# Kernel optimization log

Hardware: AMD Instinct MI355X
Metric: run time of the kernel (lower is better)

## Reference

```python
import jax, jax.numpy as jnp
from jax import lax

D_MODEL = 1024
BATCH = 8
SEQ = 2048
DEPTH = 2
DEC_BATCH = 128
DEC_SEQ = 4
PAST_LEN = 16384

W_MIX = 512
N_BRANCH = 4
RG_BLOCKS = 8
RG_BLOCK = W_MIX // RG_BLOCKS
RG_CONV = 4
RG_C = 8.0
CONF_CONV = 31
POOL_WINDOWS = (2, 4, 8, 16)
POOL_GROUPS = len(POOL_WINDOWS)
POOL_GW = W_MIX // POOL_GROUPS
POOL_BUF = max(POOL_WINDOWS) - 1
SC_CONV = 3
D_FF = -(-8 * D_MODEL // (3 * 256)) * 256
IN_COLS = 8 * W_MIX + N_BRANCH * D_MODEL
ALPHA = (2 * DEPTH) ** 0.25
BETA = (8 * DEPTH) ** -0.25
LN_EPS = 1e-5


def layer_norm(x, g, b):
    xf = x.astype(jnp.float32)
    mu = jnp.mean(xf, axis=-1, keepdims=True)
    var = jnp.mean(jnp.square(xf - mu), axis=-1, keepdims=True)
    y = (xf - mu) * lax.rsqrt(var + LN_EPS) * g.astype(jnp.float32) + b.astype(jnp.float32)
    return y.astype(x.dtype)


def causal_dwconv(buf, x, w):
    xp = jnp.concatenate([buf.astype(x.dtype), x], axis=1)
    y = lax.conv_general_dilated(xp, w[:, None, :].astype(x.dtype), window_strides=(1,), padding="VALID",
                                 dimension_numbers=("NWC", "WIO", "NWC"), feature_group_count=x.shape[-1])
    return y, xp[:, -(w.shape[0] - 1):]


def rg_lru(x, h0, w_a, b_a, w_x, b_x, lam):
    bsz, t = x.shape[0], x.shape[1]
    xb = x.reshape(bsz, t, RG_BLOCKS, RG_BLOCK)
    r = jax.nn.sigmoid(jnp.einsum('btnc,ncd->btnd', xb, w_a).reshape(bsz, t, W_MIX) + b_a)
    i = jax.nn.sigmoid(jnp.einsum('btnc,ncd->btnd', xb, w_x).reshape(bsz, t, W_MIX) + b_x)
    log_a = -RG_C * r.astype(jnp.float32) * jax.nn.softplus(-lam.astype(jnp.float32))
    a = jnp.exp(log_a)
    mult = jnp.sqrt(-jnp.expm1(2.0 * log_a))
    b = mult * (i * x).astype(jnp.float32)
    b = b.at[:, 0].add(a[:, 0] * h0.astype(jnp.float32))

    def combine(left, right):
        return (left[0] * right[0], right[0] * left[1] + right[1])

    _, h = lax.associative_scan(combine, (a, b), axis=1)
    return h.astype(x.dtype), h[:, -1].astype(x.dtype)


def pool_mixer(buf, c, start, pool_w, pool_scale):
    bsz, t = c.shape[0], c.shape[1]
    p = jnp.concatenate([buf.astype(c.dtype), c], axis=1).astype(jnp.float32)
    cs = jnp.concatenate([jnp.zeros_like(p[:, :1]), jnp.cumsum(p, axis=1)], axis=1)
    pos = start + jnp.arange(t)
    outs = []
    for g, w in enumerate(POOL_WINDOWS):
        sl = slice(g * POOL_GW, (g + 1) * POOL_GW)
        hi = cs[:, POOL_BUF + 1:POOL_BUF + 1 + t, sl]
        lo = cs[:, POOL_BUF + 1 - w:POOL_BUF + 1 - w + t, sl]
        cnt = jnp.minimum(w, pos + 1).astype(jnp.float32)[None, :, None]
        outs.append((hi - lo) / cnt - p[:, POOL_BUF:, sl])
    m = jnp.concatenate(outs, axis=-1).astype(c.dtype).reshape(bsz, t, POOL_GROUPS, POOL_GW)
    y = jnp.einsum('btgc,gcd->btgd', m, pool_w).reshape(bsz, t, W_MIX) * pool_scale
    return y, p[:, -POOL_BUF:].astype(c.dtype)


def run_layer(x, h0, rg_buf, cf_buf, pool_buf, sc_buf, start,
              w_in, rg_conv_w, rg_conv_b, rg_w_a, rg_b_a, rg_w_x, rg_b_x, rg_lambda,
              cf_conv_w, cf_conv_b, cf_ln_g, cf_ln_b, pool_w, pool_scale, sc_conv_w,
              w_branch, w_out, ln1_g, ln1_b, w_ff_gate, w_ff_up, w_ff_down, ln2_g, ln2_b):
    z = x @ w_in
    a_x, a_gate, b_val, b_gate, c_in, d_b, d_c, d_h, gates = jnp.split(
        z, [W_MIX * k for k in range(1, 9)], axis=-1)
    a_conv, rg_buf_new = causal_dwconv(rg_buf, a_x, rg_conv_w)
    a_h, h_new = rg_lru(a_conv + rg_conv_b, h0, rg_w_a, rg_b_a, rg_w_x, rg_b_x, rg_lambda)
    y_a = a_h * jax.nn.gelu(a_gate)
    glu = b_val * jax.nn.sigmoid(b_gate)
    b_conv, cf_buf_new = causal_dwconv(cf_buf, glu, cf_conv_w)
    y_b = jax.nn.silu(layer_norm(b_conv + cf_conv_b, cf_ln_g, cf_ln_b))
    y_c, pool_buf_new = pool_mixer(pool_buf, c_in, start, pool_w, pool_scale)
    sc_conv, sc_buf_new = causal_dwconv(sc_buf, d_c * d_h, sc_conv_w)
    y_d = d_b * sc_conv
    gate_parts = jnp.split(gates, N_BRANCH, axis=-1)
    branches = (y_a, y_b, y_c, y_d)
    merged = jax.nn.sigmoid(gate_parts[0]) * (branches[0] @ w_branch[0])
    for n in range(1, N_BRANCH):
        merged = merged + jax.nn.sigmoid(gate_parts[n]) * (branches[n] @ w_branch[n])
    x = layer_norm(ALPHA * x + merged @ w_out, ln1_g, ln1_b)
    f = (jax.nn.silu(x @ w_ff_gate) * (x @ w_ff_up)) @ w_ff_down
    x = layer_norm(ALPHA * x + f, ln2_g, ln2_b)
    return x, h_new, rg_buf_new, cf_buf_new, pool_buf_new, sc_buf_new


def setup_inputs(seed: int = 0) -> dict:
    key = jax.random.key(seed)
    ks = iter(jax.random.split(key, 40))
    nrm = lambda shape, s: jax.random.normal(next(ks), shape, jnp.float32) * s
    u = jax.random.uniform(next(ks), (DEPTH, W_MIX), jnp.float32, 0.9, 0.999)
    a_base = u ** (1.0 / RG_C)
    rg_lambda = jnp.log(a_base) - jnp.log1p(-a_base)
    return {
        "x_prompt": nrm((BATCH, SEQ, D_MODEL), 1.0),
        "x_sample": nrm((DEC_BATCH, DEC_SEQ, D_MODEL), 1.0),
        "state_rglru_h": nrm((DEPTH, DEC_BATCH, W_MIX), 0.5),
        "state_rglru_conv": nrm((DEPTH, DEC_BATCH, RG_CONV - 1, W_MIX), 1.0),
        "state_conformer_conv": nrm((DEPTH, DEC_BATCH, CONF_CONV - 1, W_MIX), 0.5),
        "state_pool": nrm((DEPTH, DEC_BATCH, POOL_BUF, W_MIX), 1.0),
        "state_shortconv": nrm((DEPTH, DEC_BATCH, SC_CONV - 1, W_MIX), 1.0),
        "w_in": nrm((DEPTH, D_MODEL, IN_COLS), D_MODEL ** -0.5),
        "rg_conv_w": nrm((DEPTH, RG_CONV, W_MIX), RG_CONV ** -0.5),
        "rg_conv_b": nrm((DEPTH, W_MIX), 0.01),
        "rg_w_a": nrm((DEPTH, RG_BLOCKS, RG_BLOCK, RG_BLOCK), RG_BLOCK ** -0.5),
        "rg_b_a": nrm((DEPTH, W_MIX), 0.01),
        "rg_w_x": nrm((DEPTH, RG_BLOCKS, RG_BLOCK, RG_BLOCK), RG_BLOCK ** -0.5),
        "rg_b_x": nrm((DEPTH, W_MIX), 0.01),
        "rg_lambda": rg_lambda,
        "cf_conv_w": nrm((DEPTH, CONF_CONV, W_MIX), CONF_CONV ** -0.5),
        "cf_conv_b": nrm((DEPTH, W_MIX), 0.01),
        "cf_ln_g": 1.0 + nrm((DEPTH, W_MIX), 0.02),
        "cf_ln_b": nrm((DEPTH, W_MIX), 0.02),
        "pool_w": nrm((DEPTH, POOL_GROUPS, POOL_GW, POOL_GW), POOL_GW ** -0.5),
        "pool_scale": 1.0 + nrm((DEPTH, W_MIX), 0.1),
        "sc_conv_w": nrm((DEPTH, SC_CONV, W_MIX), SC_CONV ** -0.5),
        "w_branch": nrm((DEPTH, N_BRANCH, W_MIX, D_MODEL), BETA * W_MIX ** -0.5),
        "w_out": nrm((DEPTH, D_MODEL, D_MODEL), BETA * D_MODEL ** -0.5),
        "ln1_g": 1.0 + nrm((DEPTH, D_MODEL), 0.02),
        "ln1_b": nrm((DEPTH, D_MODEL), 0.02),
        "w_ff_gate": nrm((DEPTH, D_MODEL, D_FF), D_MODEL ** -0.5),
        "w_ff_up": nrm((DEPTH, D_MODEL, D_FF), D_MODEL ** -0.5),
        "w_ff_down": nrm((DEPTH, D_FF, D_MODEL), BETA * D_FF ** -0.5),
        "ln2_g": 1.0 + nrm((DEPTH, D_MODEL), 0.02),
        "ln2_b": nrm((DEPTH, D_MODEL), 0.02),
    }


def reference(x_prompt, x_sample, state_rglru_h, state_rglru_conv, state_conformer_conv, state_pool,
              state_shortconv, w_in, rg_conv_w, rg_conv_b, rg_w_a, rg_b_a, rg_w_x, rg_b_x, rg_lambda,
              cf_conv_w, cf_conv_b, cf_ln_g, cf_ln_b, pool_w, pool_scale, sc_conv_w, w_branch, w_out,
              ln1_g, ln1_b, w_ff_gate, w_ff_up, w_ff_down, ln2_g, ln2_b):
    weights = (w_in, rg_conv_w, rg_conv_b, rg_w_a, rg_b_a, rg_w_x, rg_b_x, rg_lambda,
               cf_conv_w, cf_conv_b, cf_ln_g, cf_ln_b, pool_w, pool_scale, sc_conv_w,
               w_branch, w_out, ln1_g, ln1_b, w_ff_gate, w_ff_up, w_ff_down, ln2_g, ln2_b)
    bp = x_prompt.shape[0]
    dt = x_prompt.dtype
    yp, ys = x_prompt, x_sample
    p_new = [[] for _ in range(5)]
    s_new = [[] for _ in range(5)]
    for l in range(DEPTH):
        wl = [w[l] for w in weights]
        zero_states = (jnp.zeros((bp, W_MIX), dt),
                       jnp.zeros((bp, RG_CONV - 1, W_MIX), dt),
                       jnp.zeros((bp, CONF_CONV - 1, W_MIX), dt),
                       jnp.zeros((bp, POOL_BUF, W_MIX), dt),
                       jnp.zeros((bp, SC_CONV - 1, W_MIX), dt))
        outp = run_layer(yp, *zero_states, 0, *wl)
        outs = run_layer(ys, state_rglru_h[l], state_rglru_conv[l], state_conformer_conv[l],
                         state_pool[l], state_shortconv[l], PAST_LEN, *wl)
        yp, ys = outp[0], outs[0]
        for k in range(5):
            p_new[k].append(outp[k + 1])
            s_new[k].append(outs[k + 1])
    p_h, p_rgc, p_cf, p_pool, p_sc = [jnp.stack(v, axis=0) for v in p_new]
    s_h, s_rgc, s_cf, s_pool, s_sc = [jnp.stack(v, axis=0) for v in s_new]
    return (yp, ys, p_h, p_rgc, p_cf, p_pool, p_sc, s_h, s_rgc, s_cf, s_pool, s_sc)
```

## Files before the change

kernel.hip:

```cpp
#include <hip/hip_runtime.h>
#include <cstdio>
#include <cstdint>

#ifndef PROBE_REP
#define PROBE_REP 0
#endif
#define NREP(k) (1 + ((PROBE_REP >> (k)) & 1))
#ifndef PROBE2
#define PROBE2 0
#endif
#define NREP2(j) (1 + ((PROBE2 >> (j)) & 1))
#ifndef MK_SPLIT
#define MK_SPLIT 0
#endif

constexpr int DM = 1024, WMIX = 512, NPB = 8, SEQ = 2048, NSB = 128, DSEQ = 4;
constexpr int MP = NPB * SEQ, MS = NSB * DSEQ, M = MP + MS;
constexpr int FF = 2816, INC = 8192, ZC = 3072, YC = 2048, GC = 4096;
constexpr float LN_EPS = 1e-5f, ALPHA = 1.41421356237f;
constexpr size_t O_Y = 0, O_PH = (size_t)M * DM, O_PRGC = O_PH + 8192, O_PCF = O_PRGC + 24576, O_PPOOL = O_PCF + 245760, O_PSC = O_PPOOL + 122880,
                 O_SH = O_PSC + 16384, O_SRGC = O_SH + 131072, O_SCF = O_SRGC + 393216, O_SPOOL = O_SCF + 3932160, O_SSC = O_SPOOL + 1966080, O_END = O_SSC + 262144;
static_assert(O_END == 24403968, "output map");

__device__ __forceinline__ int opqv(int v) { asm volatile("" : "+v"(v)); return v; }
__device__ __forceinline__ int lane_now() { int l; asm volatile("v_mbcnt_lo_u32_b32 %0, -1, 0\n\tv_mbcnt_hi_u32_b32 %0, -1, %0" : "=v"(l)); return l; }
__device__ __forceinline__ int opqs(int v) { asm volatile("" : "+s"(v)); return v; }
namespace pg8 {
#define PG8_LAS __attribute__((address_space(3)))
typedef unsigned short bf16_t;
typedef short bf16x8 __attribute__((ext_vector_type(8)));
typedef float f32x4 __attribute__((ext_vector_type(4)));
typedef float f32x2 __attribute__((ext_vector_type(2)));
typedef unsigned u32x4 __attribute__((ext_vector_type(4)));
typedef unsigned u32x2 __attribute__((ext_vector_type(2)));
typedef _Float16 f16x4 __attribute__((ext_vector_type(4)));
typedef _Float16 f16x8 __attribute__((ext_vector_type(8)));
constexpr int BM = 256, BK = 64, HALF = 128, HTB = HALF * BK * 2, STAGE_BYTES = 8 * HTB, NXCD = 8, WGM = 8;

__host__ __device__ __forceinline__ int lds_byte(int r, int c) { const int st = (r >> 4) * 2 + (c >> 5), rr = r & 15, cc = c & 31, ob = rr * 64 + cc * 2; return st * 1024 + (ob ^ (((ob >> 9) & 1) << 5)); }
__host__ __device__ __forceinline__ void stage_rc(int b, int& R, int& C) { const int st = b / 1024, sb = b % 1024, swz = sb ^ (((sb >> 9) & 1) << 5); R = (st >> 1) * 16 + swz / 64; C = (st & 1) * 32 + (swz % 64) / 2; }
__host__ __device__ __forceinline__ int perm32(int rho) { const int n = rho >> 4, i = rho & 15; return 8 * (i >> 2) + 4 * n + (i & 3); }

struct Unit { int pm, pn, nt, mode, aux; long offA, offB; };
struct Gemm { const bf16_t* A; const bf16_t* Bt; int lda, ldb; };

enum { SK_PLAIN = 0, SK_P3 = 1, SK_P4 = 2, SK_P6 = 3 };
struct UnitOrder {
    int kind, nN, nwgP, nS, ntP, G, c; long offA_s; const unsigned* ready = nullptr; unsigned need = 0;
    __device__ __forceinline__ void init(int kind_, int N_, int K_, int G_, int c_, long offA_s_, bool prompt = true, bool sample = true) { kind = kind_; nN = N_ / BM; nwgP = prompt ? 64 * nN : 0; ntP = K_ / BK; G = G_; c = c_; offA_s = offA_s_;
        nS = !sample ? 0 : kind_ == SK_PLAIN ? 2 * nN : kind_ == SK_P3 ? 32 : kind_ == SK_P4 ? 128 : 88; }
    __device__ __forceinline__ bool next(int i, Unit& u, const Gemm& g) const {
        const long L = (long)i * G + c; const long ra = (long)BM * g.lda * 2, rb = (long)BM * g.ldb * 2;
        if (L < nwgP) {
            int wgid = (int)L; { const int q = nwgP / NXCD, xcd = wgid % NXCD, off = wgid / NXCD; wgid = xcd * q + off; }
            const int nig = WGM * nN; u.pm = (wgid / nig) * WGM + ((wgid % nig) % WGM); u.pn = (wgid % nig) / WGM;
            u.nt = ntP; u.mode = 0; u.aux = 0; u.offA = u.pm * ra; u.offB = u.pn * rb; return true; }
        const int s = (int)(L - nwgP); if (s >= nS) return false;
        if (kind == SK_PLAIN) { u.pm = 64 + (s & 1); u.pn = s >> 1; u.nt = ntP; u.mode = 0; u.aux = 0; u.offA = u.pm * ra; u.offB = u.pn * rb; }
        else if (kind == SK_P3) { const int n = s & 3, tile = s >> 2; u.pm = 64 + (tile & 1); u.pn = tile >> 1; u.nt = 8; u.mode = 1; u.aux = n; u.offA = u.pm * ra + 1024 * n; u.offB = u.pn * rb + 1024 * n; }
        else if (kind == SK_P4) { const int ch = s & 15, tile = s >> 4, n = ch >> 2, kin = (ch & 3) * 256; u.pm = 64 + (tile & 1); u.pn = tile >> 1; u.nt = 4; u.mode = 1; u.aux = ch;
            u.offA = offA_s + ((long)(n * 512 + (u.pm - 64) * 256) * 1024 + kin) * 2; u.offB = u.pn * rb + kin * 2; }
        else { const int ch = s % 11, tile = s / 11; u.pm = 64 + (tile & 1); u.pn = tile >> 1; u.nt = 4; u.mode = 1; u.aux = ch; u.offA = u.pm * ra + 512 * ch; u.offB = u.pn * rb + 512 * ch; }
        return true;
    }
    __device__ __forceinline__ void a_ready(const Unit& u, int wid) const {
        if (ready == nullptr || u.pm < 64) return;
        if (wid == 0) { unsigned spins = 0;
            while ((unsigned)__builtin_amdgcn_readfirstlane(__hip_atomic_load(ready, __ATOMIC_RELAXED, __HIP_MEMORY_SCOPE_AGENT)) < need) { __builtin_amdgcn_s_sleep(2); if (++spins > (1u << 20)) break; }
            __builtin_amdgcn_fence(__ATOMIC_ACQUIRE, "agent");
            asm volatile("s_waitcnt vmcnt(0)" ::: "memory"); }
        asm volatile("" ::: "memory"); __builtin_amdgcn_s_barrier(); asm volatile("" ::: "memory");
    }
};

__device__ __forceinline__ unsigned cvt_pk_bf16(float lo, float hi) { unsigned r; asm volatile("v_cvt_pk_bf16_f32 %0, %1, %2" : "=v"(r) : "v"(lo), "v"(hi)); return r; }
__device__ __forceinline__ float sigmoidf_fast(float x) { return __builtin_amdgcn_rcpf(1.0f + __builtin_amdgcn_exp2f(-1.44269504089f * x)); }
__device__ __forceinline__ float gelu_tanh(float x) { const float t = x * x, y = x * fmaf(t, -0.10294324f, -2.3022082f); return x * __builtin_amdgcn_rcpf(1.0f + __builtin_amdgcn_exp2f(y)); }

__device__ __forceinline__ void acc_zero(f32x4 (&acc)[2][2][4][2]) {
#pragma unroll
    for (int a = 0; a < 2; ++a)
#pragma unroll
        for (int b = 0; b < 2; ++b)
#pragma unroll
            for (int m = 0; m < 4; ++m)
#pragma unroll
                for (int n = 0; n < 2; ++n) acc[a][b][m][n] = (f32x4){0.f, 0.f, 0.f, 0.f};
}
__device__ __forceinline__ float* state_ptr(float* out, int R, int keep, int layer, size_t p_off, size_t s_off) {
    if (R < MP) { const int b = R >> 11, j = (R & 2047) - (2048 - keep); return j < 0 ? nullptr : out + p_off + (size_t)((layer * 8 + b) * keep + j) * 512; }
    const int s = (R - MP) >> 2, j = (R & 3) + keep - 4; return j < 0 ? nullptr : out + s_off + (size_t)((layer * 128 + s) * keep + j) * 512;
}

struct EpiMix {
// ... 128 lines not shown
        if (lane < 32) {
            const f32x2 a = P[row * 4 + 0], b = P[row * 4 + 1], c = P[row * 4 + 2], d = P[row * 4 + 3];
            const float mt = (a.x + b.x + c.x + d.x) * 0.25f;
            const float da = a.x - mt, db = b.x - mt, dc = c.x - mt, dd = d.x - mt;
            const float m2 = (a.y + b.y) + (c.y + d.y) + 64.0f * ((da * da + db * db) + (dc * dc + dd * dd));
            unsigned long long* slot = (unsigned long long*)xbuf + ((size_t)(u.pm * BM + row) * 4 + u.pn);
            __hip_atomic_store(slot, ((unsigned long long)__float_as_uint(m2) << 32) | __float_as_uint(mt), __ATOMIC_RELAXED, __HIP_MEMORY_SCOPE_AGENT);
        }
        asm volatile("s_waitcnt vmcnt(0)" ::: "memory");
        if (lane == 0) __hip_atomic_fetch_add(cnt + 64 * u.pm, 1u, __ATOMIC_RELAXED, __HIP_MEMORY_SCOPE_AGENT);
        if (wid == 0) {
            unsigned spins = 0;
            while ((unsigned)__builtin_amdgcn_readfirstlane(__hip_atomic_load(cnt + 64 * u.pm, __ATOMIC_RELAXED, __HIP_MEMORY_SCOPE_AGENT)) < 32u) { __builtin_amdgcn_s_sleep(2); if (++spins > (1u << 20)) break; }
            __builtin_amdgcn_fence(__ATOMIC_ACQUIRE, "agent");
        }
        asm volatile("s_waitcnt vmcnt(0) lgkmcnt(0)" ::: "memory"); __builtin_amdgcn_s_barrier(); asm volatile("" ::: "memory");
        if (lane < 32) {
            const unsigned long long* slot = (const unsigned long long*)xbuf + (size_t)(u.pm * BM + row) * 4; float mt[4], m2[4]; float ms = 0.f;
#pragma unroll
            for (int t = 0; t < 4; ++t) { const unsigned long long w = __hip_atomic_load(slot + t, __ATOMIC_RELAXED, __HIP_MEMORY_SCOPE_AGENT); mt[t] = __uint_as_float((unsigned)w); m2[t] = __uint_as_float((unsigned)(w >> 32)); ms += mt[t]; }
            const float mean = ms * 0.25f; float q = 0.f;
#pragma unroll
            for (int t = 0; t < 4; ++t) { const float dm = mt[t] - mean; q += m2[t] + 256.0f * dm * dm; }
            S[row] = (f32x2){mean, __builtin_amdgcn_rsqf(q * (1.0f / 1024.0f) + LN_EPS)};
        }
        asm volatile("s_waitcnt lgkmcnt(0)" ::: "memory"); __builtin_amdgcn_s_barrier(); asm volatile("" ::: "memory");
    }
};
struct EpiRes {
    static constexpr bool PERM = false, MIDK = false;
    __device__ __forceinline__ void init(f32x4 (&acc)[2][2][4][2], const Unit& u, int wr, int wc) const {
        if (u.mode) { acc_zero(acc); return; }
        const int lane_ = lane_now(), fr = lane_ & 15, fq = lane_ >> 4;
        const float* bp0 = baseP + (size_t)(u.pm * BM + wr * 64 + fr) * DM + 256 * u.pn + wc * 32 + 4 * fq;
#pragma unroll
        for (int ai = 0; ai < 2; ++ai)
#pragma unroll
            for (int m = 0; m < 4; ++m)
#pragma unroll
                for (int bj = 0; bj < 2; ++bj)
#pragma unroll
                    for (int n = 0; n < 2; ++n) acc[ai][bj][m][n] = *(const f32x4*)(bp0 + (size_t)(ai * HALF + m * 16) * DM + bj * HALF + n * 16) * ALPHA;
    }
    const float* baseP; float* out; bf16_t* xb; const float* lng; const float* lnb; float* slab; PanelStats st; PG8_LAS unsigned char* xlds; int wid;
    __device__ __forceinline__ void midk(f32x4 (&)[2][2][4][2], const Unit&, int, int, int, int, int) const {}
    __device__ __forceinline__ void operator()(f32x4 (&acc)[2][2][4][2], const Unit& u, int wr, int wc, int fr_, int fq_) const {
        const int lane_ = lane_now(), fr = lane_ & 15, fq = lane_ >> 4; (void)fr_; (void)fq_;
        const int row0 = u.pm * BM + wr * 64 + fr, c0 = 256 * u.pn + wc * 32 + 4 * fq;
        if (u.mode) {
#pragma unroll
            for (int ai = 0; ai < 2; ++ai)
#pragma unroll
                for (int m = 0; m < 4; ++m) { float* op = slab + ((size_t)u.aux * 512 + (row0 - MP) + ai * HALF + m * 16) * DM + c0;
#pragma unroll
                    for (int bj = 0; bj < 2; ++bj)
#pragma unroll
                        for (int n = 0; n < 2; ++n) *(f32x4*)(op + bj * HALF + n * 16) = acc[ai][bj][m][n]; }
            return; }
        st.run(acc, u, wr, wc, xlds, wid);
        const PG8_LAS f32x2* S = (const PG8_LAS f32x2*)(xlds + 8192);
#pragma unroll
        for (int bj = 0; bj < 2; ++bj)
#pragma unroll
            for (int n = 0; n < 2; ++n) { const int cc = c0 + bj * HALF + n * 16; const f32x4 gv = *(const f32x4*)(lng + cc), bv = *(const f32x4*)(lnb + cc);
#pragma unroll
                for (int ai = 0; ai < 2; ++ai)
#pragma unroll
                    for (int m = 0; m < 4; ++m) { const int r = ai * HALF + wr * 64 + m * 16 + fr; const f32x2 sr = S[r]; const size_t off = (size_t)(u.pm * BM + r) * DM + cc;
                        const f32x4 o = (acc[ai][bj][m][n] - sr.x) * sr.y * gv + bv; *(f32x4*)(out + off) = o;
                        if (xb) { u32x2 w; w.x = cvt_pk_bf16(o[0], o[1]); w.y = cvt_pk_bf16(o[2], o[3]); *(u32x2*)(xb + off) = w; }
                        if (m & 1) asm volatile("" ::: "memory"); } }
    }
};

struct EpiSwi {
    static constexpr bool PERM = true, MIDK = false;
    __device__ __forceinline__ void init(f32x4 (&acc)[2][2][4][2], const Unit&, int, int) const { acc_zero(acc); }
    bf16_t* H;
    __device__ __forceinline__ void midk(f32x4 (&)[2][2][4][2], const Unit&, int, int, int, int, int) const {}
    __device__ __forceinline__ void operator()(f32x4 (&acc)[2][2][4][2], const Unit& u, int wr, int wc, int fr_, int fq_) const {
        const int lane_ = lane_now(), fr = lane_ & 15, fq = lane_ >> 4; (void)fr_; (void)fq_;
        const int row0 = u.pm * BM + wr * 64 + fr, c0 = 128 * u.pn + wc * 32 + 8 * fq;
#pragma unroll
        for (int ai = 0; ai < 2; ++ai)
#pragma unroll
            for (int m = 0; m < 4; ++m) { bf16_t* rowp = H + (size_t)(row0 + ai * HALF + m * 16) * FF + c0;
                const f32x4 g0 = acc[ai][0][m][0], g1 = acc[ai][0][m][1], u0 = acc[ai][1][m][0], u1 = acc[ai][1][m][1]; f32x4 v0, v1;
#pragma unroll
                for (int i = 0; i < 4; ++i) { v0[i] = g0[i] * sigmoidf_fast(g0[i]) * u0[i]; v1[i] = g1[i] * sigmoidf_fast(g1[i]) * u1[i]; }
                u32x4 w; w.x = cvt_pk_bf16(v0[0], v0[1]); w.y = cvt_pk_bf16(v0[2], v0[3]); w.z = cvt_pk_bf16(v1[0], v1[1]); w.w = cvt_pk_bf16(v1[2], v1[3]);
                *(u32x4*)rowp = w; }
    }
};

template <class Epi, class Sched, bool ALIGN_EPI>
__device__ __forceinline__ void gemm_phase(PG8_LAS unsigned char* lds, const Gemm g, const Sched& S, const Epi& E, int wave_id) {
    const int wid = opqs(wave_id), lane = lane_now(), tid = wid * 64 + lane, wr = wid >> 2, wc = wid & 3, fr = lane & 15, fq = lane >> 4;
    unsigned voffA[2], voffB[2];
#pragma unroll
    for (int i = 0; i < 2; ++i) { int R, C; stage_rc(tid * 16 + i * 8192, R, C); const int Rb = Epi::PERM ? ((R & ~31) + perm32(R & 31)) : R;
        voffA[i] = (unsigned)(R * g.lda + C) * 2u; voffB[i] = (unsigned)(Rb * g.ldb + C) * 2u; }
    const size_t kstep = (size_t)(BK * 2);
    const size_t hstepA = (size_t)HALF * g.lda * 2, hstepB = (size_t)HALF * g.ldb * 2;
    const unsigned ldsw = (unsigned)wid * 1024u;
    const int aoff = lds_byte(wr * 64 + fr, fq * 8), boff = lds_byte(wc * 32 + fr, fq * 8);
#define PG8_SA(b, h) (((b) * 2 + (h)) * HTB)
#define PG8_SB(b, h) ((4 + (b) * 2 + (h)) * HTB)
#define PG8_STAGE(bufoff, gbase, voff) do { _Pragma("unroll") for (int _i = 0; _i < 2; ++_i) \
        __builtin_amdgcn_global_load_lds((const unsigned*)((const char*)(gbase) + (voff)[_i]), (PG8_LAS unsigned*)(lds + (bufoff) + ldsw + _i * 8192), 16, 0, 0); } while (0)
#define PG8_LDA(dst, b, h) do { _Pragma("unroll") for (int m = 0; m < 4; ++m) _Pragma("unroll") for (int k = 0; k < 2; ++k) dst[m][k] = *(const PG8_LAS bf16x8*)(lds + PG8_SA(b, h) + aoff + m * 2048 + k * 1024); } while (0)
#define PG8_LDB(dst, b, h) do { _Pragma("unroll") for (int n = 0; n < 2; ++n) _Pragma("unroll") for (int k = 0; k < 2; ++k) dst[n][k] = *(const PG8_LAS bf16x8*)(lds + PG8_SB(b, h) + boff + n * 2048 + k * 1024); } while (0)
#define PG8_MMA(ai, bj, At, Bt) do { __builtin_amdgcn_s_setprio(1); _Pragma("unroll") for (int m = 0; m < 4; ++m) _Pragma("unroll") for (int n = 0; n < 2; ++n) _Pragma("unroll") for (int k = 0; k < 2; ++k) \
        acc[ai][bj][m][n] = __builtin_amdgcn_mfma_f32_16x16x32_bf16(Bt[n][k], At[m][k], acc[ai][bj][m][n], 0, 0, 0); __builtin_amdgcn_s_setprio(0); } while (0)
#define PG8_WAIT_V(n) asm volatile("s_waitcnt vmcnt(" #n ")" ::: "memory")
#define PG8_WAIT_L(n) asm volatile("s_waitcnt lgkmcnt(" #n ")" ::: "memory")
#define PG8_BAR __builtin_amdgcn_s_barrier()
#define PG8_SCHED __builtin_amdgcn_sched_barrier(0)
    Unit cur, nxt; int ui = 0;
    if (!S.next(0, cur, g)) return;
    f32x4 acc[2][2][4][2];
    E.init(acc, cur, wr, wc);
    bf16x8 At[4][2], B0[2][2], B1[2][2];
    const char* cA = (const char*)g.A + cur.offA; const char* cB = (const char*)g.Bt + cur.offB;
    PG8_STAGE(PG8_SB(0, 0), cB, voffB); PG8_STAGE(PG8_SB(0, 1), cB + hstepB, voffB); PG8_STAGE(PG8_SA(0, 0), cA, voffA); PG8_STAGE(PG8_SA(0, 1), cA + hstepA, voffA);
    if (wr == 1) PG8_BAR;
    PG8_WAIT_V(2); PG8_BAR;
    PG8_STAGE(PG8_SB(1, 0), cB + kstep, voffB); PG8_STAGE(PG8_SA(1, 0), cA + kstep, voffA); PG8_STAGE(PG8_SB(1, 1), cB + hstepB + kstep, voffB);
    PG8_WAIT_V(6); PG8_BAR;
    for (;;) {
        const bool has_next = S.next(ui + 1, nxt, g);
        const char* nA = has_next ? (const char*)g.A + nxt.offA : cA; const char* nB = has_next ? (const char*)g.Bt + nxt.offB : cB;
        const int nt = cur.nt, TSEG = Epi::MIDK ? 8 : nt;
        for (int t0 = 0; t0 < nt; t0 += TSEG) {
        if constexpr (Epi::MIDK) { if (t0 != 0) { PG8_SCHED; E.midk(acc, cur, t0 / TSEG - 1, wr, wc, 0, 0); PG8_SCHED; } }
#pragma unroll 1
        for (int t = t0; t < t0 + TSEG; t += 2) {
            const bool last = (t == nt - 2);
            if (last && has_next) S.a_ready(nxt, wid);
            const char* a1 = cA + (size_t)(t + 1) * kstep;
            const char* a2 = last ? nA : cA + (size_t)(t + 2) * kstep; const char* b2 = last ? nB : cB + (size_t)(t + 2) * kstep;
            const char* a3 = a2 + kstep; const char* b3 = b2 + kstep;
            PG8_LDB(B0, 0, 0); PG8_LDB(B1, 0, 1); PG8_SCHED; PG8_LDA(At, 0, 0); PG8_STAGE(PG8_SA(1, 1), a1 + hstepA, voffA);
            PG8_WAIT_V(8); PG8_WAIT_L(0); PG8_BAR; PG8_MMA(0, 0, At, B0); PG8_MMA(0, 1, At, B1); PG8_BAR; PG8_SCHED;
            PG8_LDA(At, 0, 1); PG8_STAGE(PG8_SB(0, 0), b2, voffB); PG8_STAGE(PG8_SB(0, 1), b2 + hstepB, voffB); PG8_STAGE(PG8_SA(0, 0), a2, voffA);
            PG8_WAIT_V(8); PG8_WAIT_L(0); PG8_BAR; PG8_MMA(1, 0, At, B0); PG8_MMA(1, 1, At, B1); PG8_BAR; PG8_SCHED;
            PG8_LDB(B0, 1, 0); PG8_LDB(B1, 1, 1); PG8_SCHED; PG8_LDA(At, 1, 0); PG8_STAGE(PG8_SA(0, 1), a2 + hstepA, voffA);
            PG8_WAIT_V(8); PG8_WAIT_L(0); PG8_BAR; PG8_MMA(0, 0, At, B0); PG8_MMA(0, 1, At, B1); PG8_BAR; PG8_SCHED;
            PG8_LDA(At, 1, 1); PG8_STAGE(PG8_SB(1, 0), b3, voffB); PG8_STAGE(PG8_SB(1, 1), b3 + hstepB, voffB); PG8_STAGE(PG8_SA(1, 0), a3, voffA);
            PG8_WAIT_V(8); PG8_WAIT_L(0); PG8_BAR; PG8_MMA(1, 0, At, B0); PG8_MMA(1, 1, At, B1); PG8_BAR; PG8_SCHED;
        }
        }
        if constexpr (ALIGN_EPI) { if (wr == 0) PG8_BAR; }
        E(acc, cur, wr, wc, 0, 0);
        if (!has_next) break;
        cur = nxt; cA = nA; cB = nB; ++ui;
        E.init(acc, cur, wr, wc);
        if constexpr (ALIGN_EPI) { if (wr == 1) PG8_BAR; }
    }
    PG8_WAIT_V(0);
    if constexpr (!ALIGN_EPI) { if (wr == 0) PG8_BAR; }
    PG8_BAR;
#undef PG8_SA
#undef PG8_SB
#undef PG8_STAGE
// ... 509 lines not shown
    for (int r = 0; r < 4; ++r) { const int k = 15 + r;
        const float s2 = pb[k] + pb[k - 1], s4 = s2 + pb[k - 2] + pb[k - 3], s8 = s4 + (pb[k - 4] + pb[k - 5]) + (pb[k - 6] + pb[k - 7]);
        float s16 = s8;
#pragma unroll
        for (int j = 8; j < 16; ++j) s16 += pb[k - j];
        const float mv = (gsel == 0 ? s2 * 0.5f : gsel == 1 ? s4 * 0.25f : gsel == 2 ? s8 * 0.125f : s16 * 0.0625f) - pb[k];
        (Yr + (size_t)r * YC + 1024)[ch] = f2bf(mv); }
#pragma unroll
    for (int r = 0; r < 4; ++r) (Yr + (size_t)r * YC + 1536)[ch] = f2bf(dbv[r] * (w0 * u[r] + w1 * u[r + 1] + w2 * u[r + 2]));
    __syncthreads();
    if (F.wave < 4) ln_silu_row(obuf + F.wave * 512, F.in[I_CFG] + layer * 512, F.in[I_CFBB] + layer * 512, Yr + (size_t)F.wave * YC + 512, F.lane);
}

struct Args { const float* in[31]; float* out; unsigned char* ws; int ph_lo, ph_hi; };
__global__ void __launch_bounds__(NWAVES * 64, 2) hybrid_fwd(Args args) {
    extern __shared__ __attribute__((aligned(16))) unsigned char lds[];
    Frame F;
    F.lds = (LAS unsigned char*)lds;
    F.MISC = (volatile LAS unsigned*)(F.lds + MISC_OFF);
    const int wave0 = __builtin_amdgcn_readfirstlane((int)threadIdx.x >> 6);
    F.lane = lane_now(); F.wave = wave0; F.tid = F.wave * 64 + F.lane;
    F.G = gridDim.x; F.bid = blockIdx.x;
    F.ws = args.ws; F.out = args.out; F.ctl = (gu32*)(args.ws + WS_CTL);
    F.in = args.in;
    for (int u = F.tid; u < (LDS_BYTES - LDSCTL_OFF) / 4; u += NWAVES * 64) ((LAS unsigned*)(F.lds + LDSCTL_OFF))[u] = 0u;
    __syncthreads();
    XcdBarrier bar; bar.bar = (unsigned*)(F.ctl + CW_BAR); bar.x = 0; bar.st = nullptr;
    if (!MK_SPLIT) bar = xcd_barrier_post((unsigned*)(F.ctl + CW_BAR), F.MISC + 8);
    const int lo = args.ph_lo, hi = args.ph_hi;
#define IN(k) (lo <= (k) && (k) < hi)
#define REFRESH() do { F.lane = lane_now(); F.wave = opqs(wave0); F.tid = F.wave * 64 + F.lane; F.bid = opqs((int)blockIdx.x); } while (0)
#define SEAM(k) do { if (IN(k) && IN((k) + 1)) xcd_barrier(bar); } while (0)
    bf16* WA = (bf16*)(F.ws + WS_WA); bf16* XB = (bf16*)(F.ws + WS_XB); bf16* Y = (bf16*)(F.ws + WS_Y); bf16* Zm = (bf16*)(F.ws + WS_ZG); _Float16* Gb = (_Float16*)(F.ws + WS_ZG);
    bf16* Hb = (bf16*)(F.ws + WS_ZG); bf16* Bt3 = (bf16*)(F.ws + WS_BT3); bf16* Bt4 = (bf16*)(F.ws + WS_BT4); bf16* Bt5 = (bf16*)(F.ws + WS_BT5); bf16* Bt6 = (bf16*)(F.ws + WS_BT6);

    if (IN(0)) { REFRESH(); convert_matrix<RM_WIN>(F, F.in[I_WIN], DM, INC, WA, DM, 0, 0, F.bid * NWAVES + F.wave, F.G * NWAVES, 0, 0, F.G == 256 ? 128 : 0); REFRESH(); x_to_bf16(F, XB); }
    SEAM(0);

    const bool fast = F.G == 256;
    for (int l = 0; l < 2; ++l) {
        const int pb = 1 + 9 * l;
        if (IN(pb + 0)) for (int rep = 0; rep < NREP(0); ++rep) { if (rep) xcd_barrier(bar);
            if (fast && l == 1 && rep == 0) { REFRESH();
                ln_rows(F, F.out, F.out, F.in[I_LN2G], F.in[I_LN2B], XB, F.out + (size_t)MP * DM, (const float*)(F.ws + WS_SLAB), 11, 32); publish_ready(F, F.ctl + CW_RDY + 64 * 1); }
            pg8::Gemm g{XB, WA, DM, DM}; pg8::UnitOrder S; S.init(pg8::SK_PLAIN, 4096, DM, F.G, F.bid, 0); pg8::EpiMix E{Zm, F.out, l};
            if (fast && l == 1) { S.ready = (const unsigned*)(F.ctl + CW_RDY + 64 * 1); S.need = (unsigned)F.G; }
            pg8::gemm_phase<pg8::EpiMix, pg8::UnitOrder, true>(F.lds + RING_OFF, g, S, E, wave0);
            if (F.G == 256 && F.bid >= 32) {
                REFRESH(); const int gw = (F.bid - 32) * NWAVES + F.wave, NGW = 224 * NWAVES; const float* wbr = F.in[I_WBR] + (size_t)l * 4 * 512 * 1024;
                convert_matrix<RM_ID>(F, wbr, 512, 1024, Bt3, 2048, 0, 0, gw, NGW, 0);
                convert_matrix<RM_ID>(F, wbr + (size_t)512 * 1024, 512, 1024, Bt3, 2048, 512, 0, gw, NGW, 256);
                convert_matrix<RM_ID>(F, wbr + (size_t)3 * 512 * 1024, 512, 1024, Bt3, 2048, 1536, 0, gw, NGW, 512);
                convert_matrix<RM_ID>(F, F.in[I_WOUT] + (size_t)l * DM * DM, DM, DM, Bt4, DM, 0, 0, gw, NGW, 768);
                REFRESH(); compose_pool(F, l, Bt3, gw, NGW, 1280);
                REFRESH(); convert_matrix<RM_WIN>(F, F.in[I_WIN] + (size_t)l * DM * INC, DM, INC, WA, DM, 0, 0, gw, NGW, 0, 128, 128); } }
        SEAM(pb + 0);
        if (IN(pb + 1)) for (int rep = 0; rep < NREP(1); ++rep) { if (rep) xcd_barrier(bar);
            __syncthreads(); REFRESH();
            for (int r2 = 0; r2 < NREP2(0); ++r2) for (int it = F.bid; it < 256; it += F.G) { a_prompt_item(F, l, it, Zm, Y); __syncthreads(); }
            REFRESH();
            for (int r2 = 0; r2 < NREP2(1); ++r2) for (int it = (F.bid + 128) % F.G; it < 128; it += F.G) a_sample_task(F, l, 8 * it + F.wave, Zm, Y);
            __syncthreads(); REFRESH();
            const bool rebal = F.G == 256, gemm_wg = rebal && F.bid >= 128 && F.bid < 160;
            for (int r2 = 0; r2 < NREP2(2); ++r2) { if (!gemm_wg) for (int it = F.bid; it < 256; it += F.G) { b_prompt_item(F, l, it, Zm, Y); __syncthreads(); }
                if (rebal && F.bid >= 160 && F.bid < 192) { b_prompt_item(F, l, F.bid - 32, Zm, Y); __syncthreads(); } }
            REFRESH();
            for (int r2 = 0; r2 < NREP2(3); ++r2) { if (!gemm_wg) for (int it = F.bid; it < 256; it += F.G) { cd_prompt_item(F, l, it, Zm, Y); __syncthreads(); }
                if (rebal && F.bid >= 192 && F.bid < 224) { cd_prompt_item(F, l, F.bid - 64, Zm, Y); __syncthreads(); } }
            REFRESH();
            for (int r2 = 0; r2 < NREP2(4); ++r2) for (int it = F.bid; it < 128; it += F.G) { s_sample_item(F, l, it, Zm, Y); __syncthreads(); }
            if (F.G == 256 && F.bid >= 128 && F.bid < 160) {
                pg8::Gemm g{XB, WA + (size_t)4096 * DM, DM, DM}; pg8::UnitOrder S; S.init(pg8::SK_PLAIN, 4096, DM, 32, F.bid - 128, 0, false, true); pg8::EpiGate E{Gb};
                pg8::gemm_phase<pg8::EpiGate, pg8::UnitOrder, true>(F.lds + RING_OFF, g, S, E, wave0); }
            REFRESH();
            const float* wbr = F.in[I_WBR] + (size_t)l * 4 * 512 * 1024;
            if (F.G != 256) { const int gw = F.bid * NWAVES + F.wave, NGW = F.G * NWAVES;
                convert_matrix<RM_ID>(F, wbr, 512, 1024, Bt3, 2048, 0, 0, gw, NGW); convert_matrix<RM_ID>(F, wbr + (size_t)512 * 1024, 512, 1024, Bt3, 2048, 512, 0, gw, NGW);
                convert_matrix<RM_ID>(F, wbr + (size_t)3 * 512 * 1024, 512, 1024, Bt3, 2048, 1536, 0, gw, NGW); convert_matrix<RM_ID>(F, F.in[I_WOUT] + (size_t)l * DM * DM, DM, DM, Bt4, DM, 0, 0, gw, NGW);
                REFRESH(); compose_pool(F, l, Bt3, gw, NGW); }
        }
        SEAM(pb + 1);
        if (IN(pb + 2)) for (int rep = 0; rep < NREP(2); ++rep) { if (rep) xcd_barrier(bar); pg8::Gemm g{XB, WA + (size_t)4096 * DM, DM, DM}; pg8::UnitOrder S; S.init(pg8::SK_PLAIN, 4096, DM, F.G, F.bid, 0, true, F.G != 256); pg8::EpiGate E{Gb};
            pg8::gemm_phase<pg8::EpiGate, pg8::UnitOrder, true>(F.lds + RING_OFF, g, S, E, wave0); }
        SEAM(pb + 2);
        if (IN(pb + 3)) for (int rep = 0; rep < NREP(3); ++rep) { if (rep) xcd_barrier(bar); pg8::Gemm g{Y, Bt3, 2048, 2048}; pg8::UnitOrder S; S.init(pg8::SK_P3, DM, 2048, F.G, F.bid, 0); pg8::EpiMerge E{Gb, XB, (bf16*)(F.ws + WS_MB4S)};
            pg8::gemm_phase<pg8::EpiMerge, pg8::UnitOrder, true>(F.lds + RING_OFF, g, S, E, wave0);
            if (F.G == 256 && F.bid >= 32 && rep + 1 == NREP(3)) {
                REFRESH(); const int gw = (F.bid - 32) * NWAVES + F.wave, NGW = 224 * NWAVES;
                convert_matrix<RM_GU>(F, F.in[I_WG] + (size_t)l * DM * FF, DM, FF, Bt5, DM, 0, 0, gw, NGW, 0);
                convert_matrix<RM_GU>(F, F.in[I_WU] + (size_t)l * DM * FF, DM, FF, Bt5, DM, 0, 128, gw, NGW, 1408); } }
        SEAM(pb + 3);
        if (IN(pb + 4)) for (int rep = 0; rep < 1; ++rep) { pg8::Gemm g{XB, Bt4, DM, DM}; pg8::UnitOrder S; S.init(pg8::SK_P4, DM, DM, F.G, F.bid, (long)(WS_MB4S - WS_XB));
            pg8::EpiRes E{l == 0 ? F.in[I_XP] : F.out, F.out, XB, F.in[I_LN1G] + l * DM, F.in[I_LN1B] + l * DM, (float*)(F.ws + WS_SLAB),
                          pg8::PanelStats{(unsigned*)(F.ws + WS_XCH + (size_t)(2 * l) * 512 * 1024), (unsigned*)(F.ctl + CW_SEAM + (2 * l) * SEAM_BANK)}, F.lds + XLDS_OFF, wave0};
            pg8::gemm_phase<pg8::EpiRes, pg8::UnitOrder, true>(F.lds + RING_OFF, g, S, E, wave0);
}
        SEAM(pb + 4);
        if (IN(pb + 5) && !fast) for (int rep = 0; rep < NREP(5); ++rep) { if (rep) xcd_barrier(bar);
            REFRESH();
            ln_rows(F, F.out, rep + 1 < NREP(5) ? (float*)(F.ws + WS_Y) : F.out, F.in[I_LN1G] + l * DM, F.in[I_LN1B] + l * DM, rep + 1 < NREP(5) ? nullptr : XB, l == 0 ? F.in[I_XS] : F.out + (size_t)MP * DM, (const float*)(F.ws + WS_SLAB), 16);
            REFRESH();
            if (F.G != 256) { const int gw = F.bid * NWAVES + F.wave, NGW = F.G * NWAVES;
                convert_matrix<RM_GU>(F, F.in[I_WG] + (size_t)l * DM * FF, DM, FF, Bt5, DM, 0, 0, gw, NGW); convert_matrix<RM_GU>(F, F.in[I_WU] + (size_t)l * DM * FF, DM, FF, Bt5, DM, 0, 128, gw, NGW);
                convert_matrix<RM_ID>(F, F.in[I_WD] + (size_t)l * FF * DM, FF, DM, Bt6, FF, 0, 0, gw, NGW); }
        }
        if (!fast) SEAM(pb + 5);
        if (IN(pb + 6)) for (int rep = 0; rep < NREP(6); ++rep) { if (rep) xcd_barrier(bar);
            if (fast && rep == 0) { REFRESH();
                ln_rows(F, F.out, F.out, F.in[I_LN1G] + l * DM, F.in[I_LN1B] + l * DM, XB, l == 0 ? F.in[I_XS] : F.out + (size_t)MP * DM, (const float*)(F.ws + WS_SLAB), 16, 172); publish_ready(F, F.ctl + CW_RDY + 64 * (2 * l)); }
            pg8::Gemm g{XB, Bt5, DM, DM}; pg8::UnitOrder S; S.init(pg8::SK_PLAIN, 2 * FF, DM, F.G, F.bid, 0); pg8::EpiSwi E{Hb};
            if (fast) { S.ready = (const unsigned*)(F.ctl + CW_RDY + 64 * (2 * l)); S.need = (unsigned)F.G; }
            pg8::gemm_phase<pg8::EpiSwi, pg8::UnitOrder, true>(F.lds + RING_OFF, g, S, E, wave0);
            if (F.G == 256 && F.bid >= 172 && rep + 1 == NREP(6)) {
                REFRESH(); const int gw = (F.bid - 172) * NWAVES + F.wave, NGW = 84 * NWAVES;
                convert_matrix<RM_ID>(F, F.in[I_WD] + (size_t)l * FF * DM, FF, DM, Bt6, FF, 0, 0, gw, NGW, 0);
            } }
        SEAM(pb + 6);
        if (IN(pb + 7)) for (int rep = 0; rep < 1; ++rep) { pg8::Gemm g{Hb, Bt6, FF, FF}; pg8::UnitOrder S; S.init(pg8::SK_P6, DM, FF, F.G, F.bid, 0); pg8::EpiRes E{F.out, F.out, l == 0 ? XB : nullptr, F.in[I_LN2G] + l * DM, F.in[I_LN2B] + l * DM, (float*)(F.ws + WS_SLAB),
                          pg8::PanelStats{(unsigned*)(F.ws + WS_XCH + (size_t)(2 * l + 1) * 512 * 1024), (unsigned*)(F.ctl + CW_SEAM + (2 * l + 1) * SEAM_BANK)}, F.lds + XLDS_OFF, wave0};
            pg8::gemm_phase<pg8::EpiRes, pg8::UnitOrder, true>(F.lds + RING_OFF, g, S, E, wave0);
            if (F.G == 256 && F.bid >= 88 && l == 0) {
                REFRESH(); convert_matrix<RM_WIN>(F, F.in[I_WIN] + (size_t)DM * INC, DM, INC, WA, DM, 0, 0, (F.bid - 88) * NWAVES + F.wave, 168 * NWAVES, 0, 0, 128); } }
        SEAM(pb + 7);
        if (IN(pb + 8) && !(fast && l == 0)) for (int rep = 0; rep < NREP(8); ++rep) { if (rep) xcd_barrier(bar);
            REFRESH();
            ln_rows(F, F.out, rep + 1 < NREP(8) ? (float*)(F.ws + WS_Y) : F.out, F.in[I_LN2G] + l * DM, F.in[I_LN2B] + l * DM, (l == 0 && rep + 1 == NREP(8)) ? XB : nullptr, F.out + (size_t)MP * DM, (const float*)(F.ws + WS_SLAB), 11);
            REFRESH();
            if (l == 0 && F.G != 256) convert_matrix<RM_WIN>(F, F.in[I_WIN] + (size_t)DM * INC, DM, INC, WA, DM, 0, 0, F.bid * NWAVES + F.wave, F.G * NWAVES);
        }
        if (l == 0 && !fast) SEAM(pb + 8);
    }
#undef IN
#undef SEAM
#undef REFRESH
}

extern "C" void kernel_launch(void* const* d_in, const int* in_sizes, int n_in, void* d_out, int out_size, void* d_ws, size_t ws_size, hipStream_t stream) {
    static int grid = 0;
    if (grid == 0) {
        if (n_in != 31 || out_size != (int)O_END || ws_size < WS_END) { fprintf(stderr, "kernel_launch: unexpected sizes n_in %d out %d ws %zu\n", n_in, out_size, ws_size); grid = -1; return; }
        int dev = 0, cus = 0, per_cu = 0;
        if (hipGetDevice(&dev) != hipSuccess || hipDeviceGetAttribute(&cus, hipDeviceAttributeMultiprocessorCount, dev) != hipSuccess) { grid = -1; return; }
        if (hipFuncSetAttribute((const void*)hybrid_fwd, hipFuncAttributeMaxDynamicSharedMemorySize, LDS_BYTES) != hipSuccess) { fprintf(stderr, "kernel_launch: hipFuncSetAttribute failed\n"); grid = -1; return; }
        if (hipOccupancyMaxActiveBlocksPerMultiprocessor(&per_cu, (const void*)hybrid_fwd, NWAVES * 64, LDS_BYTES) != hipSuccess || per_cu < 1)
            fprintf(stderr, "kernel_launch: occupancy query reports %d workgroups per CU\n", per_cu);
        (void)hipGetLastError();
        grid = cus;
    }
    if (grid < 0) return;
    if (hipMemsetAsync((char*)d_ws + WS_CTL, 0, CTL_ZERO_BYTES, stream) != hipSuccess) { fprintf(stderr, "kernel_launch: memset failed\n"); return; }
    Args a{};
// ... 10 lines not shown
```

Before: 1.784 ms.

## Keep residual stream in bf16 between blocks, skip fp32 out writes

```diff
diff --git a/kernel.hip b/kernel.hip
--- a/kernel.hip
+++ b/kernel.hip
@@ -42,7 +42,7 @@
 __host__ __device__ __forceinline__ int perm32(int rho) { const int n = rho >> 4, i = rho & 15; return 8 * (i >> 2) + 4 * n + (i & 3); }
 
 struct Unit { int pm, pn, nt, mode, aux; long offA, offB; };
-struct Gemm { const bf16_t* A; const bf16_t* Bt; int lda, ldb; };
+struct Gemm { const bf16_t* A; const bf16_t* Bt; int lda, ldb; const bf16_t* As; };
 
 enum { SK_PLAIN = 0, SK_P3 = 1, SK_P4 = 2, SK_P6 = 3 };
 struct UnitOrder {
@@ -59,7 +59,7 @@
         if (kind == SK_PLAIN) { u.pm = 64 + (s & 1); u.pn = s >> 1; u.nt = ntP; u.mode = 0; u.aux = 0; u.offA = u.pm * ra; u.offB = u.pn * rb; }
         else if (kind == SK_P3) { const int n = s & 3, tile = s >> 2; u.pm = 64 + (tile & 1); u.pn = tile >> 1; u.nt = 8; u.mode = 1; u.aux = n; u.offA = u.pm * ra + 1024 * n; u.offB = u.pn * rb + 1024 * n; }
         else if (kind == SK_P4) { const int ch = s & 15, tile = s >> 4, n = ch >> 2, kin = (ch & 3) * 256; u.pm = 64 + (tile & 1); u.pn = tile >> 1; u.nt = 4; u.mode = 1; u.aux = ch;
-            u.offA = offA_s + ((long)(n * 512 + (u.pm - 64) * 256) * 1024 + kin) * 2; u.offB = u.pn * rb + kin * 2; }
+            u.offA = ((long)(n * 512 + (u.pm - 64) * 256) * 1024 + kin) * 2; u.offB = u.pn * rb + kin * 2; }
         else { const int ch = s % 11, tile = s / 11; u.pm = 64 + (tile & 1); u.pn = tile >> 1; u.nt = 4; u.mode = 1; u.aux = ch; u.offA = u.pm * ra + 512 * ch; u.offB = u.pn * rb + 512 * ch; }
         return true;
     }
@@ -254,7 +254,18 @@
     __device__ __forceinline__ void init(f32x4 (&acc)[2][2][4][2], const Unit& u, int wr, int wc) const {
         if (u.mode) { acc_zero(acc); return; }
         const int lane_ = lane_now(), fr = lane_ & 15, fq = lane_ >> 4;
-        const float* bp0 = baseP + (size_t)(u.pm * BM + wr * 64 + fr) * DM + 256 * u.pn + wc * 32 + 4 * fq;
+        const size_t e0 = (size_t)(u.pm * BM + wr * 64 + fr) * DM + 256 * u.pn + wc * 32 + 4 * fq;
+        if (base16) {
+#pragma unroll
+            for (int ai = 0; ai < 2; ++ai)
+#pragma unroll
+                for (int m = 0; m < 4; ++m)
+#pragma unroll
+                    for (int bj = 0; bj < 2; ++bj)
+#pragma unroll
+                        for (int n = 0; n < 2; ++n) { const u32x2 w = *(const u32x2*)(base16 + e0 + (size_t)(ai * HALF + m * 16) * DM + bj * HALF + n * 16);
+                            acc[ai][bj][m][n] = (f32x4){__uint_as_float(w.x << 16), __uint_as_float(w.x & 0xffff0000u), __uint_as_float(w.y << 16), __uint_as_float(w.y & 0xffff0000u)} * ALPHA; }
+            return; }
 #pragma unroll
         for (int ai = 0; ai < 2; ++ai)
 #pragma unroll
@@ -262,9 +273,9 @@
 #pragma unroll
                 for (int bj = 0; bj < 2; ++bj)
 #pragma unroll
-                    for (int n = 0; n < 2; ++n) acc[ai][bj][m][n] = *(const f32x4*)(bp0 + (size_t)(ai * HALF + m * 16) * DM + bj * HALF + n * 16) * ALPHA;
-    }
-    const float* baseP; float* out; bf16_t* xb; const float* lng; const float* lnb; float* slab; PanelStats st; PG8_LAS unsigned char* xlds; int wid;
+                    for (int n = 0; n < 2; ++n) acc[ai][bj][m][n] = *(const f32x4*)(baseP + e0 + (size_t)(ai * HALF + m * 16) * DM + bj * HALF + n * 16) * ALPHA;
+    }
+    const float* baseP; const bf16_t* base16; float* out; bf16_t* xb; const float* lng; const float* lnb; float* slab; PanelStats st; PG8_LAS unsigned char* xlds; int wid;
     __device__ __forceinline__ void midk(f32x4 (&)[2][2][4][2], const Unit&, int, int, int, int, int) const {}
     __device__ __forceinline__ void operator()(f32x4 (&acc)[2][2][4][2], const Unit& u, int wr, int wc, int fr_, int fq_) const {
         const int lane_ = lane_now(), fr = lane_ & 15, fq = lane_ >> 4; (void)fr_; (void)fq_;
@@ -289,7 +300,7 @@
                 for (int ai = 0; ai < 2; ++ai)
 #pragma unroll
                     for (int m = 0; m < 4; ++m) { const int r = ai * HALF + wr * 64 + m * 16 + fr; const f32x2 sr = S[r]; const size_t off = (size_t)(u.pm * BM + r) * DM + cc;
-                        const f32x4 o = (acc[ai][bj][m][n] - sr.x) * sr.y * gv + bv; *(f32x4*)(out + off) = o;
+                        const f32x4 o = (acc[ai][bj][m][n] - sr.x) * sr.y * gv + bv; if (out) *(f32x4*)(out + off) = o;
                         if (xb) { u32x2 w; w.x = cvt_pk_bf16(o[0], o[1]); w.y = cvt_pk_bf16(o[2], o[3]); *(u32x2*)(xb + off) = w; }
                         if (m & 1) asm volatile("" ::: "memory"); } }
     }
@@ -343,7 +354,7 @@
     f32x4 acc[2][2][4][2];
     E.init(acc, cur, wr, wc);
     bf16x8 At[4][2], B0[2][2], B1[2][2];
-    const char* cA = (const char*)g.A + cur.offA; const char* cB = (const char*)g.Bt + cur.offB;
+    const char* cA = (const char*)(cur.mode ? g.As : g.A) + cur.offA; const char* cB = (const char*)g.Bt + cur.offB;
     PG8_STAGE(PG8_SB(0, 0), cB, voffB); PG8_STAGE(PG8_SB(0, 1), cB + hstepB, voffB); PG8_STAGE(PG8_SA(0, 0), cA, voffA); PG8_STAGE(PG8_SA(0, 1), cA + hstepA, voffA);
     if (wr == 1) PG8_BAR;
     PG8_WAIT_V(2); PG8_BAR;
@@ -351,7 +362,7 @@
     PG8_WAIT_V(6); PG8_BAR;
     for (;;) {
         const bool has_next = S.next(ui + 1, nxt, g);
-        const char* nA = has_next ? (const char*)g.A + nxt.offA : cA; const char* nB = has_next ? (const char*)g.Bt + nxt.offB : cB;
+        const char* nA = has_next ? (const char*)(nxt.mode ? g.As : g.A) + nxt.offA : cA; const char* nB = has_next ? (const char*)g.Bt + nxt.offB : cB;
         const int nt = cur.nt, TSEG = Epi::MIDK ? 8 : nt;
         for (int t0 = 0; t0 < nt; t0 += TSEG) {
         if constexpr (Epi::MIDK) { if (t0 != 0) { PG8_SCHED; E.midk(acc, cur, t0 / TSEG - 1, wr, wc, 0, 0); PG8_SCHED; } }
@@ -927,7 +938,8 @@
 #define REFRESH() do { F.lane = lane_now(); F.wave = opqs(wave0); F.tid = F.wave * 64 + F.lane; F.bid = opqs((int)blockIdx.x); } while (0)
 #define SEAM(k) do { if (IN(k) && IN((k) + 1)) xcd_barrier(bar); } while (0)
     bf16* WA = (bf16*)(F.ws + WS_WA); bf16* XB = (bf16*)(F.ws + WS_XB); bf16* Y = (bf16*)(F.ws + WS_Y); bf16* Zm = (bf16*)(F.ws + WS_ZG); _Float16* Gb = (_Float16*)(F.ws + WS_ZG);
-    bf16* Hb = (bf16*)(F.ws + WS_ZG); bf16* Bt3 = (bf16*)(F.ws + WS_BT3); bf16* Bt4 = (bf16*)(F.ws + WS_BT4); bf16* Bt5 = (bf16*)(F.ws + WS_BT5); bf16* Bt6 = (bf16*)(F.ws + WS_BT6);
+    bf16* Hb = (bf16*)(F.ws + WS_ZG); bf16* MB = (bf16*)F.out;
+ bf16* Bt3 = (bf16*)(F.ws + WS_BT3); bf16* Bt4 = (bf16*)(F.ws + WS_BT4); bf16* Bt5 = (bf16*)(F.ws + WS_BT5); bf16* Bt6 = (bf16*)(F.ws + WS_BT6);
 
     if (IN(0)) { REFRESH(); convert_matrix<RM_WIN>(F, F.in[I_WIN], DM, INC, WA, DM, 0, 0, F.bid * NWAVES + F.wave, F.G * NWAVES, 0, 0, F.G == 256 ? 128 : 0); REFRESH(); x_to_bf16(F, XB); }
     SEAM(0);
@@ -938,7 +950,7 @@
         if (IN(pb + 0)) for (int rep = 0; rep < NREP(0); ++rep) { if (rep) xcd_barrier(bar);
             if (fast && l == 1 && rep == 0) { REFRESH();
                 ln_rows(F, F.out, F.out, F.in[I_LN2G], F.in[I_LN2B], XB, F.out + (size_t)MP * DM, (const float*)(F.ws + WS_SLAB), 11, 32); publish_ready(F, F.ctl + CW_RDY + 64 * 1); }
-            pg8::Gemm g{XB, WA, DM, DM}; pg8::UnitOrder S; S.init(pg8::SK_PLAIN, 4096, DM, F.G, F.bid, 0); pg8::EpiMix E{Zm, F.out, l};
+            pg8::Gemm g{XB, WA, DM, DM, XB}; pg8::UnitOrder S; S.init(pg8::SK_PLAIN, 4096, DM, F.G, F.bid, 0); pg8::EpiMix E{Zm, F.out, l};
             if (fast && l == 1) { S.ready = (const unsigned*)(F.ctl + CW_RDY + 64 * 1); S.need = (unsigned)F.G; }
             pg8::gemm_phase<pg8::EpiMix, pg8::UnitOrder, true>(F.lds + RING_OFF, g, S, E, wave0);
             if (F.G == 256 && F.bid >= 32) {
@@ -965,7 +977,7 @@
             REFRESH();
             for (int r2 = 0; r2 < NREP2(4); ++r2) for (int it = F.bid; it < 128; it += F.G) { s_sample_item(F, l, it, Zm, Y); __syncthreads(); }
             if (F.G == 256 && F.bid >= 128 && F.bid < 160) {
-                pg8::Gemm g{XB, WA + (size_t)4096 * DM, DM, DM}; pg8::UnitOrder S; S.init(pg8::SK_PLAIN, 4096, DM, 32, F.bid - 128, 0, false, true); pg8::EpiGate E{Gb};
+                pg8::Gemm g{XB, WA + (size_t)4096 * DM, DM, DM, XB}; pg8::UnitOrder S; S.init(pg8::SK_PLAIN, 4096, DM, 32, F.bid - 128, 0, false, true); pg8::EpiGate E{Gb};
                 pg8::gemm_phase<pg8::EpiGate, pg8::UnitOrder, true>(F.lds + RING_OFF, g, S, E, wave0); }
             REFRESH();
             const float* wbr = F.in[I_WBR] + (size_t)l * 4 * 512 * 1024;
@@ -975,18 +987,18 @@
                 REFRESH(); compose_pool(F, l, Bt3, gw, NGW); }
         }
         SEAM(pb + 1);
-        if (IN(pb + 2)) for (int rep = 0; rep < NREP(2); ++rep) { if (rep) xcd_barrier(bar); pg8::Gemm g{XB, WA + (size_t)4096 * DM, DM, DM}; pg8::UnitOrder S; S.init(pg8::SK_PLAIN, 4096, DM, F.G, F.bid, 0, true, F.G != 256); pg8::EpiGate E{Gb};
+        if (IN(pb + 2)) for (int rep = 0; rep < NREP(2); ++rep) { if (rep) xcd_barrier(bar); pg8::Gemm g{XB, WA + (size_t)4096 * DM, DM, DM, XB}; pg8::UnitOrder S; S.init(pg8::SK_PLAIN, 4096, DM, F.G, F.bid, 0, true, F.G != 256); pg8::EpiGate E{Gb};
             pg8::gemm_phase<pg8::EpiGate, pg8::UnitOrder, true>(F.lds + RING_OFF, g, S, E, wave0); }
         SEAM(pb + 2);
-        if (IN(pb + 3)) for (int rep = 0; rep < NREP(3); ++rep) { if (rep) xcd_barrier(bar); pg8::Gemm g{Y, Bt3, 2048, 2048}; pg8::UnitOrder S; S.init(pg8::SK_P3, DM, 2048, F.G, F.bid, 0); pg8::EpiMerge E{Gb, XB, (bf16*)(F.ws + WS_MB4S)};
+        if (IN(pb + 3)) for (int rep = 0; rep < NREP(3); ++rep) { if (rep) xcd_barrier(bar); pg8::Gemm g{Y, Bt3, 2048, 2048, Y}; pg8::UnitOrder S; S.init(pg8::SK_P3, DM, 2048, F.G, F.bid, 0); pg8::EpiMerge E{Gb, MB, (bf16*)(F.ws + WS_MB4S)};
             pg8::gemm_phase<pg8::EpiMerge, pg8::UnitOrder, true>(F.lds + RING_OFF, g, S, E, wave0);
             if (F.G == 256 && F.bid >= 32 && rep + 1 == NREP(3)) {
                 REFRESH(); const int gw = (F.bid - 32) * NWAVES + F.wave, NGW = 224 * NWAVES;
                 convert_matrix<RM_GU>(F, F.in[I_WG] + (size_t)l * DM * FF, DM, FF, Bt5, DM, 0, 0, gw, NGW, 0);
                 convert_matrix<RM_GU>(F, F.in[I_WU] + (size_t)l * DM * FF, DM, FF, Bt5, DM, 0, 128, gw, NGW, 1408); } }
         SEAM(pb + 3);
-        if (IN(pb + 4)) for (int rep = 0; rep < 1; ++rep) { pg8::Gemm g{XB, Bt4, DM, DM}; pg8::UnitOrder S; S.init(pg8::SK_P4, DM, DM, F.G, F.bid, (long)(WS_MB4S - WS_XB));
-            pg8::EpiRes E{l == 0 ? F.in[I_XP] : F.out, F.out, XB, F.in[I_LN1G] + l * DM, F.in[I_LN1B] + l * DM, (float*)(F.ws + WS_SLAB),
+        if (IN(pb + 4)) for (int rep = 0; rep < 1; ++rep) { pg8::Gemm g{MB, Bt4, DM, DM, (const bf16*)(F.ws + WS_MB4S)}; pg8::UnitOrder S; S.init(pg8::SK_P4, DM, DM, F.G, F.bid, 0);
+            pg8::EpiRes E{l == 0 ? F.in[I_XP] : nullptr, l == 0 ? nullptr : XB, nullptr, XB, F.in[I_LN1G] + l * DM, F.in[I_LN1B] + l * DM, (float*)(F.ws + WS_SLAB),
                           pg8::PanelStats{(unsigned*)(F.ws + WS_XCH + (size_t)(2 * l) * 512 * 1024), (unsigned*)(F.ctl + CW_SEAM + (2 * l) * SEAM_BANK)}, F.lds + XLDS_OFF, wave0};
             pg8::gemm_phase<pg8::EpiRes, pg8::UnitOrder, true>(F.lds + RING_OFF, g, S, E, wave0);
 }
@@ -1003,7 +1015,7 @@
         if (IN(pb + 6)) for (int rep = 0; rep < NREP(6); ++rep) { if (rep) xcd_barrier(bar);
             if (fast && rep == 0) { REFRESH();
                 ln_rows(F, F.out, F.out, F.in[I_LN1G] + l * DM, F.in[I_LN1B] + l * DM, XB, l == 0 ? F.in[I_XS] : F.out + (size_t)MP * DM, (const float*)(F.ws + WS_SLAB), 16, 172); publish_ready(F, F.ctl + CW_RDY + 64 * (2 * l)); }
-            pg8::Gemm g{XB, Bt5, DM, DM}; pg8::UnitOrder S; S.init(pg8::SK_PLAIN, 2 * FF, DM, F.G, F.bid, 0); pg8::EpiSwi E{Hb};
+            pg8::Gemm g{XB, Bt5, DM, DM, XB}; pg8::UnitOrder S; S.init(pg8::SK_PLAIN, 2 * FF, DM, F.G, F.bid, 0); pg8::EpiSwi E{Hb};
             if (fast) { S.ready = (const unsigned*)(F.ctl + CW_RDY + 64 * (2 * l)); S.need = (unsigned)F.G; }
             pg8::gemm_phase<pg8::EpiSwi, pg8::UnitOrder, true>(F.lds + RING_OFF, g, S, E, wave0);
             if (F.G == 256 && F.bid >= 172 && rep + 1 == NREP(6)) {
@@ -1011,7 +1023,7 @@
                 convert_matrix<RM_ID>(F, F.in[I_WD] + (size_t)l * FF * DM, FF, DM, Bt6, FF, 0, 0, gw, NGW, 0);
             } }
         SEAM(pb + 6);
-        if (IN(pb + 7)) for (int rep = 0; rep < 1; ++rep) { pg8::Gemm g{Hb, Bt6, FF, FF}; pg8::UnitOrder S; S.init(pg8::SK_P6, DM, FF, F.G, F.bid, 0); pg8::EpiRes E{F.out, F.out, l == 0 ? XB : nullptr, F.in[I_LN2G] + l * DM, F.in[I_LN2B] + l * DM, (float*)(F.ws + WS_SLAB),
+        if (IN(pb + 7)) for (int rep = 0; rep < 1; ++rep) { pg8::Gemm g{Hb, Bt6, FF, FF, Hb}; pg8::UnitOrder S; S.init(pg8::SK_P6, DM, FF, F.G, F.bid, 0); pg8::EpiRes E{nullptr, XB, l == 1 ? F.out : nullptr, l == 0 ? XB : nullptr, F.in[I_LN2G] + l * DM, F.in[I_LN2B] + l * DM, (float*)(F.ws + WS_SLAB),
                           pg8::PanelStats{(unsigned*)(F.ws + WS_XCH + (size_t)(2 * l + 1) * 512 * 1024), (unsigned*)(F.ctl + CW_SEAM + (2 * l + 1) * SEAM_BANK)}, F.lds + XLDS_OFF, wave0};
             pg8::gemm_phase<pg8::EpiRes, pg8::UnitOrder, true>(F.lds + RING_OFF, g, S, E, wave0);
             if (F.G == 256 && F.bid >= 88 && l == 0) {
```

Result: faster. 1.721 ms (-3.5%).
